# Performance work log

Measured on AMD Instinct MI355X. Metric: run time of the kernel, lower is better.

Reference implementation:

```python
import math
import jax
import jax.numpy as jnp
from jax import lax
import numpy as np

D_MODEL = 1024
BATCH = 4
SEQ = 8192
DEPTH = 2

HEAD_DIM = 64
GRID_W = 64
NEG_INF = -1e30

MLA_HEADS = 4
MLA_NOPE = 64
MLA_ROPE = 32
MLA_V = 64
Q_LORA = 256
KV_LORA = 128
ROPE_THETA = 10000.0
Q_BLOCK = 128

SWA_HEADS = 4
SWA_KV_HEADS = 2
SWA_HALF = 128

NA_HEADS = 4
NA_KH_MAX = 8
NA_KW = 16

DIL_CONFIGS = ((128, 1), (512, 4), (2048, 16))
DIL_GROUPS = 3
DIL_HEADS = 4

T5_BUCKETS = 32
T5_MAX_DIST = 1024
T5_HEADS = SWA_HEADS + DIL_GROUPS * DIL_HEADS

N_BRANCH = 4
BRANCH_W = 256
D_FF = 4 * D_MODEL
PLE_DIM = 256

SPLIT_WIDTHS = (Q_LORA, KV_LORA, MLA_ROPE,
                SWA_HEADS * HEAD_DIM, SWA_KV_HEADS * HEAD_DIM, SWA_KV_HEADS * HEAD_DIM,
                3 * NA_HEADS * HEAD_DIM, 3 * DIL_GROUPS * DIL_HEADS * HEAD_DIM,
                N_BRANCH * D_MODEL)
IN_COLS = sum(SPLIT_WIDTHS)


def layer_norm(x, g, b, eps=1e-5):
    xf = x.astype(jnp.float32)
    mu = xf.mean(-1, keepdims=True)
    var = jnp.square(xf - mu).mean(-1, keepdims=True)
    y = (xf - mu) * lax.rsqrt(var + eps) * g.astype(jnp.float32) + b.astype(jnp.float32)
    return y.astype(x.dtype)


def rms_norm(x, g, eps=1e-6):
    xf = x.astype(jnp.float32)
    y = xf * lax.rsqrt(jnp.mean(jnp.square(xf), -1, keepdims=True) + eps) * g.astype(jnp.float32)
    return y.astype(x.dtype)


def rope(x, positions):
    half = x.shape[-1] // 2
    inv = ROPE_THETA ** (-jnp.arange(half, dtype=jnp.float32) / half)
    ang = positions.astype(jnp.float32)[:, None] * inv[None, :]
    shape = (ang.shape[0],) + (1,) * (x.ndim - 3) + (half,)
    cos, sin = jnp.cos(ang).reshape(shape), jnp.sin(ang).reshape(shape)
    x1, x2 = x[..., :half].astype(jnp.float32), x[..., half:].astype(jnp.float32)
    return jnp.concatenate([x1 * cos - x2 * sin, x1 * sin + x2 * cos], -1).astype(x.dtype)


def t5_bucket(rel):
    nb = T5_BUCKETS // 2
    max_exact = nb // 2
    n = jnp.abs(rel)
    large = max_exact + (jnp.log(jnp.maximum(n, 1).astype(jnp.float32) / max_exact)
                         / math.log(T5_MAX_DIST / max_exact) * (nb - max_exact)).astype(jnp.int32)
    large = jnp.minimum(large, nb - 1)
    return jnp.where(rel > 0, nb, 0) + jnp.where(n < max_exact, n, large)


def band_offsets(half):
    return jnp.arange(3 * half)[None, :] - half - jnp.arange(half)[:, None]


def banded_attention(q, k, v, half, bias, sink=None):
    bsz, L, hk, g, dh = q.shape
    nb = -(-L // half)
    lp = nb * half
    q = jnp.pad(q, ((0, 0), (0, lp - L), (0, 0), (0, 0), (0, 0)))
    kv_pad = ((0, 0), (half, lp - L + half), (0, 0), (0, 0))

    def windows(t):
        tb = jnp.pad(t, kv_pad).reshape(bsz, nb + 2, half, hk, dh)
        return jnp.concatenate([tb[:, :-2], tb[:, 1:-1], tb[:, 2:]], axis=2)

    kw, vw = windows(k), windows(v)
    qb = q.reshape(bsz, nb, half, hk, g, dh)
    s = jnp.einsum('bnqhgd,bnkhd->bnhgqk', qb, kw).astype(jnp.float32) * dh ** -0.5
    s = s + bias.astype(jnp.float32)
    rel = band_offsets(half)
    kpos = jnp.arange(nb)[:, None] * half - half + jnp.arange(3 * half)[None, :]
    mask = (jnp.abs(rel) <= half)[None] & ((kpos >= 0) & (kpos < L))[:, None, :]
    s = jnp.where(mask[None, :, None, None], s, NEG_INF)
    m = s.max(-1)
    if sink is not None:
        sk = sink.astype(jnp.float32)[:, :, None]
        m = jnp.maximum(m, sk)
    e = jnp.exp(s - m[..., None])
    den = e.sum(-1)
    if sink is not None:
        den = den + jnp.exp(sk - m)
    pr = (e / den[..., None]).astype(v.dtype)
    o = jnp.einsum('bnhgqk,bnkhd->bnqhgd', pr, vw).reshape(bsz, lp, hk, g, dh)[:, :L]
    lse = (m + jnp.log(den)).transpose(0, 1, 4, 2, 3).reshape(bsz, lp, hk, g)[:, :L]
    return o, lse


def mla_attention(cq_in, ckv_in, kr_in, g_q, w_uq, g_kv, w_ukv, positions):
    bsz, S, _ = cq_in.shape
    q = (rms_norm(cq_in, g_q) @ w_uq).reshape(bsz, S, MLA_HEADS, MLA_NOPE + MLA_ROPE)
    q_nope, q_rope = q[..., :MLA_NOPE], rope(q[..., MLA_NOPE:], positions)
    kv = (rms_norm(ckv_in, g_kv) @ w_ukv).reshape(bsz, S, MLA_HEADS, MLA_NOPE + MLA_V)
    k_nope, v = kv[..., :MLA_NOPE], kv[..., MLA_NOPE:]
    k_rope = rope(kr_in, positions)
    scale = (MLA_NOPE + MLA_ROPE) ** -0.5
    nq = S // Q_BLOCK

    def to_blocks(t):
        return jnp.moveaxis(t.reshape(bsz, nq, Q_BLOCK, *t.shape[2:]), 1, 0)

    def block(args):
        qn, qr = args
        s = (jnp.einsum('bqhd,bkhd->bhqk', qn, k_nope)
             + jnp.einsum('bqhr,bkr->bhqk', qr, k_rope)).astype(jnp.float32) * scale
        pr = jax.nn.softmax(s, axis=-1).astype(v.dtype)
        return jnp.einsum('bhqk,bkhd->bqhd', pr, v)

    o = lax.map(block, (to_blocks(q_nope), to_blocks(q_rope)))
    return jnp.moveaxis(o, 0, 1).reshape(bsz, S, MLA_HEADS * MLA_V)


def neighborhood_attention(q, k, v, rpb):
    bsz, S, H, dh = q.shape
    rows = S // GRID_W
    kh = min(NA_KH_MAX, rows)
    q = q.reshape(bsz, rows, GRID_W, H, dh)
    k = k.reshape(bsz, rows, GRID_W, H, dh)
    v = v.reshape(bsz, rows, GRID_W, H, dh)
    r = jnp.arange(rows)
    row_idx = jnp.clip(r - kh // 2, 0, rows - kh)[:, None] + jnp.arange(kh)[None, :]
    kr = jnp.take(k, row_idx, axis=1)
    vr = jnp.take(v, row_idx, axis=1)
    c = jnp.arange(GRID_W)
    col_start = jnp.clip(c - NA_KW // 2, 0, GRID_W - NA_KW)
    col_ok = (c[None, :] >= col_start[:, None]) & (c[None, :] < col_start[:, None] + NA_KW)
    dr = row_idx - r[:, None] + (NA_KH_MAX - 1)
    dc = jnp.clip(c[None, :] - c[:, None], -(NA_KW - 1), NA_KW - 1) + (NA_KW - 1)
    bias = rpb[:, dr[:, None, :, None], dc[None, :, None, :]]
    s = jnp.einsum('brchd,brawhd->brhcaw', q, kr).astype(jnp.float32) * dh ** -0.5
    s = s + bias.astype(jnp.float32).transpose(1, 0, 2, 3, 4)[None]
    s = jnp.where(col_ok[:, None, :], s, NEG_INF)
    pr = jax.nn.softmax(s.reshape(bsz, rows, H, GRID_W, kh * GRID_W), axis=-1)
    pr = pr.reshape(s.shape).astype(v.dtype)
    o = jnp.einsum('brhcaw,brawhd->brchd', pr, vr)
    return o.reshape(bsz, S, H * dh)


def dilated_attention(q, k, v, rel_bias):
    bsz, S, _, H, dh = q.shape
    outs, lses = [], []
    for g, (window, r) in enumerate(DIL_CONFIGS):
        half = window // (2 * r)
        L = S // r

        def fold(t):
            return t.reshape(bsz, L, r, *t.shape[2:]).swapaxes(1, 2).reshape(bsz * r, L, *t.shape[2:])

        def unfold(t):
            return t.reshape(bsz, r, L, *t.shape[2:]).swapaxes(1, 2).reshape(bsz, S, *t.shape[2:])

        lo = SWA_HEADS + g * DIL_HEADS
        bias = rel_bias[t5_bucket(band_offsets(half) * r)][..., lo:lo + DIL_HEADS]
        bias = bias.transpose(2, 0, 1)[:, None]
        o, lse = banded_attention(fold(q[:, :, g])[:, :, :, None], fold(k[:, :, g]),
                                  fold(v[:, :, g]), half, bias)
        outs.append(unfold(o[:, :, :, 0]))
        lses.append(unfold(lse[:, :, :, 0]))
    w = jax.nn.softmax(jnp.stack(lses), axis=0)
    o = jnp.einsum('gbsh,gbshd->bshd', w, jnp.stack(outs).astype(jnp.float32))
    return o.reshape(bsz, S, H * dh).astype(q.dtype)


def setup_inputs(seed: int = 0) -> dict:
    key = jax.random.key(seed)
    ks = jax.random.split(key, 22)
    beta = (8 * DEPTH) ** -0.25

    def nrm(k, shape, scale):
        return jax.random.normal(k, shape, jnp.float32) * scale

    L = DEPTH
    return {
        'x': nrm(ks[0], (BATCH, SEQ, D_MODEL), 1.0),
        'p': nrm(ks[1], (DEPTH, BATCH, SEQ, PLE_DIM), 1.0),
        'ln_emb_g': 1.0 + nrm(ks[2], (D_MODEL,), 0.02),
        'ln_emb_b': nrm(ks[3], (D_MODEL,), 0.02),
        'rel_bias': nrm(ks[4], (T5_BUCKETS, T5_HEADS), 0.2),
        'w_in': nrm(ks[5], (L, D_MODEL, IN_COLS), D_MODEL ** -0.5),
        'mla_q_norm': 1.0 + nrm(ks[6], (L, Q_LORA), 0.02),
        'mla_w_uq': nrm(ks[7], (L, Q_LORA, MLA_HEADS * (MLA_NOPE + MLA_ROPE)), Q_LORA ** -0.5),
        'mla_kv_norm': 1.0 + nrm(ks[8], (L, KV_LORA), 0.02),
        'mla_w_ukv': nrm(ks[9], (L, KV_LORA, MLA_HEADS * (MLA_NOPE + MLA_V)), KV_LORA ** -0.5),
        'swa_sink': nrm(ks[10], (L, SWA_HEADS), 1.0),
        'na_rpb': nrm(ks[11], (L, NA_HEADS, 2 * NA_KH_MAX - 1, 2 * NA_KW - 1), 0.2),
        'w_branch': nrm(ks[12], (L, N_BRANCH, BRANCH_W, D_MODEL), BRANCH_W ** -0.5),
        'w_out': nrm(ks[13], (L, D_MODEL, D_MODEL), beta * D_MODEL ** -0.5),
        'ln1_g': 1.0 + nrm(ks[14], (L, D_MODEL), 0.02),
        'ln1_b': nrm(ks[15], (L, D_MODEL), 0.02),
        'w_ff1': nrm(ks[16], (L, D_MODEL, D_FF), beta * D_MODEL ** -0.5),
        'w_ff2': nrm(ks[17], (L, D_FF, D_MODEL), beta * D_FF ** -0.5),
        'w_ple': nrm(ks[18], (L, PLE_DIM, D_MODEL), beta * PLE_DIM ** -0.5),
        'w_ple_gate': nrm(ks[19], (L, D_MODEL, D_MODEL), D_MODEL ** -0.5),
        'ln2_g': 1.0 + nrm(ks[20], (L, D_MODEL), 0.02),
        'ln2_b': nrm(ks[21], (L, D_MODEL), 0.02),
    }


def reference(x, p, ln_emb_g, ln_emb_b, rel_bias, w_in, mla_q_norm, mla_w_uq, mla_kv_norm,
              mla_w_ukv, swa_sink, na_rpb, w_branch, w_out, ln1_g, ln1_b, w_ff1, w_ff2,
              w_ple, w_ple_gate, ln2_g, ln2_b):
    bsz, S, _ = x.shape
    positions = jnp.arange(S)
    alpha = (2 * DEPTH) ** 0.25
    offsets = [int(o) for o in np.cumsum(SPLIT_WIDTHS[:-1])]
    g_swa = SWA_HEADS // SWA_KV_HEADS
    bias_swa = rel_bias[t5_bucket(band_offsets(SWA_HALF))][..., :SWA_HEADS]
    bias_swa = bias_swa.transpose(2, 0, 1).reshape(SWA_KV_HEADS, g_swa, SWA_HALF, 3 * SWA_HALF)

    h = layer_norm(x, ln_emb_g, ln_emb_b)
    for i in range(DEPTH):
        z = h @ w_in[i]
        a_q, a_kv, a_kr, b_q, b_k, b_v, c_qkv, d_qkv, gates = jnp.split(z, offsets, axis=-1)
        y_a = mla_attention(a_q, a_kv, a_kr, mla_q_norm[i], mla_w_uq[i], mla_kv_norm[i],
                            mla_w_ukv[i], positions)
        o_b, _ = banded_attention(b_q.reshape(bsz, S, SWA_KV_HEADS, g_swa, HEAD_DIM),
                                  b_k.reshape(bsz, S, SWA_KV_HEADS, HEAD_DIM),
                                  b_v.reshape(bsz, S, SWA_KV_HEADS, HEAD_DIM),
                                  SWA_HALF, bias_swa, swa_sink[i].reshape(SWA_KV_HEADS, g_swa))
        y_b = o_b.reshape(bsz, S, SWA_HEADS * HEAD_DIM)
        c = c_qkv.reshape(bsz, S, 3, NA_HEADS, HEAD_DIM)
        y_c = neighborhood_attention(c[:, :, 0], c[:, :, 1], c[:, :, 2], na_rpb[i])
        d = d_qkv.reshape(bsz, S, 3, DIL_GROUPS, DIL_HEADS, HEAD_DIM)
        y_d = dilated_attention(d[:, :, 0], d[:, :, 1], d[:, :, 2], rel_bias)
        gate = jax.nn.sigmoid(gates.reshape(bsz, S, N_BRANCH, D_MODEL))
        branches = (y_a, y_b, y_c, y_d)
        merged = gate[:, :, 0] * (branches[0] @ w_branch[i, 0])
        for n in range(1, N_BRANCH):
# ... rest of the reference not shown
```

## Files before the change

### kernel.hip

```cpp
#include <hip/hip_runtime.h>
#include <hip/hip_cooperative_groups.h>
#include <cstdio>
#include <cstdint>
namespace cg = cooperative_groups;

#define LAS __attribute__((address_space(3)))
#define DI __device__ __forceinline__
typedef unsigned short bf16_t;
typedef short bf16x8 __attribute__((ext_vector_type(8)));
typedef short s16x4 __attribute__((ext_vector_type(4)));
typedef float f32x4 __attribute__((ext_vector_type(4)));
typedef float f32x2 __attribute__((ext_vector_type(2)));
typedef float f32x16 __attribute__((ext_vector_type(16)));
typedef unsigned u32x4 __attribute__((ext_vector_type(4)));
typedef unsigned u32x2 __attribute__((ext_vector_type(2)));
typedef __bf16 bf16x2_t __attribute__((ext_vector_type(2)));

#ifndef N_LAUNCH_MODE
#define N_LAUNCH_MODE 1
#endif

constexpr int T = 32768, S = 8192, DM = 1024, FF = 4096, INC = 8096, ZC = 4096, NL = 2;
constexpr int C_AQ = 0, C_AKV = 256, C_AKR = 384, C_BQ = 416, C_BK = 672, C_BV = 800, C_CQ = 928, C_CK = 1184, C_CV = 1440,
              C_DQ = 1696, C_DK = 2464, C_DV = 3232, C_G = 4000;
// ... 234 lines not shown
    PG8_WAIT_V(6); PG8_BAR;
    for (;;) {
        const bool has_next = S_.next(ui + 1, nxt);
        const char* nA = has_next ? (const char*)g.A + S_.aoff(nxt, g) : cA; const char* nB = has_next ? (const char*)g.Bt + S_.boff(nxt, g) : cB;
        for (int t = 0; t < nt; t += 2) {
            const bool last = (t == nt - 2);
            const char* a1 = cA + (size_t)(t + 1) * kstep;
            const char* a2 = last ? nA : cA + (size_t)(t + 2) * kstep; const char* b2 = last ? nB : cB + (size_t)(t + 2) * kstep;
            const char* a3 = a2 + kstep; const char* b3 = b2 + kstep;
            PG8_LDB(B0, 0, 0); PG8_LDB(B1, 0, 1); PG8_SCHED; PG8_LDA(At, 0, 0); PG8_STAGE(PG8_SA(1, 1), a1 + hstepA, voffA);
            PG8_WAIT_V(8); PG8_WAIT_L(0); PG8_BAR; PG8_MMA(0, 0, At, B0); PG8_MMA(0, 1, At, B1); PG8_BAR; PG8_SCHED;
            PG8_LDA(At, 0, 1); PG8_STAGE(PG8_SB(0, 0), b2, voffB); PG8_STAGE(PG8_SB(0, 1), b2 + hstepB, voffB); PG8_STAGE(PG8_SA(0, 0), a2, voffA);
            PG8_WAIT_V(8); PG8_WAIT_L(0); PG8_BAR; PG8_MMA(1, 0, At, B0); PG8_MMA(1, 1, At, B1); PG8_BAR; PG8_SCHED;
            PG8_LDB(B0, 1, 0); PG8_LDB(B1, 1, 1); PG8_SCHED; PG8_LDA(At, 1, 0); PG8_STAGE(PG8_SA(0, 1), a2 + hstepA, voffA);
            PG8_WAIT_V(8); PG8_WAIT_L(0); PG8_BAR; PG8_MMA(0, 0, At, B0); PG8_MMA(0, 1, At, B1); PG8_BAR; PG8_SCHED;
            PG8_LDA(At, 1, 1); PG8_STAGE(PG8_SB(1, 0), b3, voffB); PG8_STAGE(PG8_SB(1, 1), b3 + hstepB, voffB); PG8_STAGE(PG8_SA(1, 0), a3, voffA);
            PG8_WAIT_V(8); PG8_WAIT_L(0); PG8_BAR; PG8_MMA(1, 0, At, B0); PG8_MMA(1, 1, At, B1); PG8_BAR; PG8_SCHED;
        }
        if (wr == 0) PG8_BAR;
        { const int l2 = lane_id(); E(acc, cur, wr, wc, l2 & 15, l2 >> 4); }
        if (!has_next) break;
#pragma unroll
        for (int a = 0; a < 2; ++a)
#pragma unroll
            for (int b = 0; b < 2; ++b)
#pragma unroll
                for (int m = 0; m < 4; ++m)
#pragma unroll
                    for (int n = 0; n < 2; ++n) acc[a][b][m][n] = (f32x4){0.f, 0.f, 0.f, 0.f};
        cur = nxt; cA = nA; cB = nB; ++ui;
        if (wr == 1) PG8_BAR;
    }
    PG8_WAIT_V(0);
    PG8_BAR;
#undef PG8_SA
#undef PG8_SB
#undef PG8_STAGE
#undef PG8_LDA
#undef PG8_LDB
#undef PG8_MMA
#undef PG8_WAIT_V
#undef PG8_WAIT_L
#undef PG8_BAR
#undef PG8_SCHED
}
}

struct AttnP {
    const bf16_t* ZQ; const bf16_t* QM; const bf16_t* KVM; const bf16_t* KR; bf16_t* Y; bf16_t* ZQw; float* LSE;
    const float* LUTS; const float* LUTD; const float* rpb; const float* sink; const float* COS;
};
constexpr int A_VP = 144, A_LUT = 114688, A_WSF = A_LUT + 2048, A_END = A_WSF + 2048;

template <int VAR> DI void attn_unit(LAS unsigned char* lds, const AttnP& P, const int u, const int wave_s) {
    constexpr int NKS = (VAR == 0) ? 6 : 4, QB = 1, QPW = 32 * QB;
    constexpr int A_TK = (VAR == 0) ? 128 : (VAR == 1 ? 256 : 384), NBUF = (VAR == 0) ? 2 : 1, A_KP = (VAR == 0) ? 208 : 144, NLD = A_TK / 64;
    constexpr int A_KB = 0, A_VB = NBUF * A_TK * A_KP;
    static_assert(A_VB + NBUF * A_TK * A_VP <= A_LUT, "attention tiles vs LDS map");
    int tid_ = wave_s * 64 + lane_id(); asm volatile("" : "+v"(tid_));
    const int tid = tid_, lane = tid & 63, r32 = lane & 31, hi = lane >> 5, w = __builtin_amdgcn_readfirstlane(tid >> 6);
    LAS float* LUT = (LAS float*)(lds + A_LUT);
    LAS float* WSF = (LAS float*)(lds + A_WSF) + w * 64;
    int b, h, qt, g = 0, r = 1, res = 0, L = S, j0 = 0;
    if (VAR == 0) { qt = u & 31; h = (u >> 5) & 3; b = u >> 7; j0 = 256 * qt; }
    else if (VAR == 3) { qt = u & 31; h = (u >> 5) & 3; b = u / 384; g = (u >> 7) % 3; r = (g == 0) ? 1 : (g == 1 ? 4 : 16); L = S / r; const int tpr = 32 / r; res = qt / tpr; j0 = 256 * (qt % tpr); }
    else { qt = u & 31; h = (u >> 5) & 3; b = u >> 7; j0 = 256 * qt; }
    const size_t tb = (size_t)b * S;
    const int qw = j0 + QPW * w;
    if (VAR == 1) { for (int i = tid; i < 257; i += 512) LUT[i] = P.LUTS[h * 260 + i]; }
    if (VAR == 2) { for (int i = tid; i < 465; i += 512) LUT[i] = P.rpb[h * 465 + i] * LOG2E; }
    if (VAR == 3) { for (int i = tid; i < 129; i += 512) LUT[i] = P.LUTD[(g * 4 + h) * 132 + i]; }
    bf16x8 qf[QB][NKS];
#pragma unroll
    for (int qb = 0; qb < QB; ++qb) {
        const int qi = qw + 32 * qb + r32;
        const bf16_t* qp;
        if (VAR == 0) qp = P.QM + (tb + qi) * 384 + h * 96;
        else if (VAR == 1) qp = P.ZQ + (tb + qi) * ZC + C_BQ + h * 64;
        else if (VAR == 2) qp = P.ZQ + (tb + qi) * ZC + C_CQ + h * 64;
        else qp = P.ZQ + (tb + res + (size_t)r * qi) * ZC + C_DQ + g * 256 + h * 64;
#pragma unroll
        for (int ks = 0; ks < NKS; ++ks) qf[qb][ks] = *(const bf16x8*)(qp + 16 * ks + 8 * hi);
        if (VAR == 0) {
            const float* cp = P.COS + qi * 16 + 8 * hi; const float* sp = cp + S * 16;
            const f32x4 c0 = *(const f32x4*)cp, c1 = *(const f32x4*)(cp + 4), s0 = *(const f32x4*)sp, s1 = *(const f32x4*)(sp + 4);
            const u32x4 a4 = __builtin_bit_cast(u32x4, qf[qb][4]), a5 = __builtin_bit_cast(u32x4, qf[qb][5]);
            u32x4 o4, o5;
#define ROPE2(k, ca, cb, sa, sb) { const float x1l = bf_lo(a4[k]), x1h = bf_hi(a4[k]), x2l = bf_lo(a5[k]), x2h = bf_hi(a5[k]); \
                o4[k] = cvt_pk(x1l * ca - x2l * sa, x1h * cb - x2h * sb); o5[k] = cvt_pk(x1l * sa + x2l * ca, x1h * sb + x2h * cb); }
            ROPE2(0, c0[0], c0[1], s0[0], s0[1]) ROPE2(1, c0[2], c0[3], s0[2], s0[3]) ROPE2(2, c1[0], c1[1], s1[0], s1[1]) ROPE2(3, c1[2], c1[3], s1[2], s1[3])
#undef ROPE2
            qf[qb][4] = __builtin_bit_cast(bf16x8, o4); qf[qb][5] = __builtin_bit_cast(bf16x8, o5);
        }
    }
    int NT, kfirst;
    if (VAR == 0) { NT = S / A_TK; kfirst = 0; }
    else if (VAR == 1) { NT = 2; kfirst = j0 - 128; }
    else if (VAR == 2) { const int f = min(max(4 * qt - 4, 0), 120); NT = 2; kfirst = 64 * f; }
    else { NT = 1; kfirst = j0 - 64; }
    float m_run[QB], l_run[QB];
    f32x16 o[QB][2];
#pragma unroll
    for (int qb = 0; qb < QB; ++qb) {
        m_run[qb] = (VAR == 0) ? 0.f : -1e30f; l_run[qb] = 0.f;
        if (VAR == 1) { m_run[qb] = P.sink[h] * LOG2E; l_run[qb] = (hi == 0) ? 1.0f : 0.0f; }
#pragma unroll
        for (int i = 0; i < 16; ++i) { o[qb][0][i] = 0.f; o[qb][1][i] = 0.f; }
    }
    const float c2 = 0.125f * LOG2E;
    const int qrow = (qw >> 6), qc = (qw & 63) + r32;
    const int r0 = min(max(qrow - 4, 0), 120), cs = min(max(qc - 8, 0), 48);
    const int srow = tid >> 3, sch = tid & 7, srow2 = tid >> 2, sch2 = tid & 3;
    u32x4 kreg[NLD], vreg[NLD], rreg;
    auto load_tile = [&](int t) {
#pragma unroll
        for (int i = 0; i < NLD; ++i) {
            const int kidx = kfirst + A_TK * t + srow + 64 * i;
            if (VAR == 0) {
                const bf16_t* kp = P.KVM + (tb + kidx) * 512 + h * 128 + sch * 8;
                kreg[i] = *(const u32x4*)kp; vreg[i] = *(const u32x4*)(kp + 64);
            } else if (VAR == 1) {
                const int kc = min(max(kidx, 0), S - 1); const bf16_t* base = P.ZQ + (tb + kc) * ZC + (h >> 1) * 64 + sch * 8;
                kreg[i] = *(const u32x4*)(base + C_BK); vreg[i] = *(const u32x4*)(base + C_BV);
            } else if (VAR == 2) {
                const int kc = min(kidx, S - 1); const bf16_t* base = P.ZQ + (tb + kc) * ZC + h * 64 + sch * 8;
                kreg[i] = *(const u32x4*)(base + C_CK); vreg[i] = *(const u32x4*)(base + C_CV);
            } else {
                const int kc = min(max(kidx, 0), L - 1); const bf16_t* base = P.ZQ + (tb + res + (size_t)r * kc) * ZC + g * 256 + h * 64 + sch * 8;
                kreg[i] = *(const u32x4*)(base + C_DK); vreg[i] = *(const u32x4*)(base + C_DV);
            }
        }
        if (VAR == 0) rreg = *(const u32x4*)(P.KR + (tb + kfirst + A_TK * t + srow2) * 32 + sch2 * 8);
    };
    auto store_tile = [&](int buf) {
#pragma unroll
        for (int i = 0; i < NLD; ++i) {
            *(LAS u32x4*)(lds + A_KB + buf * A_TK * A_KP + (srow + 64 * i) * A_KP + sch * 16) = kreg[i];
            *(LAS u32x4*)(lds + A_VB + buf * A_TK * A_VP + (srow + 64 * i) * A_VP + sch * 16) = vreg[i];
        }
        if (VAR == 0) *(LAS u32x4*)(lds + A_KB + buf * A_TK * A_KP + srow2 * A_KP + 128 + sch2 * 16) = rreg;
    };
    load_tile(0); store_tile(0);
    __syncthreads();
    const int tq = lane & 15, tq_q = tq >> 2, tq_p = tq & 3, blk = (lane >> 4) & 1;
    float mxt[QB];
    if (VAR == 0) {
#pragma unroll
        for (int qb = 0; qb < QB; ++qb) {
            f32x16 s0;
#pragma unroll
            for (int i = 0; i < 16; ++i) s0[i] = 0.f;
#pragma unroll
            for (int ks = 0; ks < NKS; ++ks) {
                const bf16x8 kf = *(LAS const bf16x8*)(lds + A_KB + r32 * A_KP + (16 * ks + 8 * hi) * 2);
                s0 = __builtin_amdgcn_mfma_f32_32x32x16_bf16(kf, qf[qb][ks], s0, 0, 0, 0);
            }
            float mx = s0[0];
#pragma unroll
            for (int i = 1; i < 16; ++i) mx = fmaxf(mx, s0[i]);
            m_run[qb] = xhalf_max(mx); mxt[qb] = -INFINITY;
        }
    }
    for (int t = 0; t < NT; ++t) {
        if (t + 1 < NT) load_tile(t + 1);
        const int buf = (NBUF == 2) ? (t & 1) : 0;
#pragma unroll (VAR == 0 ? 4 : 2)
        for (int sb = 0; sb < A_TK / 32; ++sb) {
            const int kb = kfirst + A_TK * t + 32 * sb;
            bool act = true;
            if (VAR == 1) act = (kb + 31 >= max(qw - 128, 0)) && (kb <= min(qw + 159, S - 1));
            if (VAR == 2) { const int kr = kb >> 6; act = (kr >= r0) && (kr < r0 + 8); }
            if (VAR == 3) act = (kb + 31 >= max(qw - 64, 0)) && (kb <= min(qw + 95, L - 1));
            if (!act) continue;
            LAS const unsigned char* Kb = lds + A_KB + buf * A_TK * A_KP + (32 * sb) * A_KP;
            LAS const unsigned char* Vb = lds + A_VB + buf * A_TK * A_VP + (32 * sb) * A_VP;
            f32x16 s[QB];
#pragma unroll
            for (int qb = 0; qb < QB; ++qb)
#pragma unroll
                for (int i = 0; i < 16; ++i) s[qb][i] = (VAR == 0) ? -m_run[qb] : 0.f;
#pragma unroll
            for (int ks = 0; ks < NKS; ++ks) {
                const bf16x8 kf = *(LAS const bf16x8*)(Kb + r32 * A_KP + (16 * ks + 8 * hi) * 2);
#pragma unroll
                for (int qb = 0; qb < QB; ++qb) s[qb] = __builtin_amdgcn_mfma_f32_32x32x16_bf16(kf, qf[qb][ks], s[qb], 0, 0, 0);
            }
            bf16x8 pf[QB][2];
#pragma unroll
            for (int qb = 0; qb < QB; ++qb) {
                if (VAR == 1 || VAR == 3) {
                    const int HALFW = (VAR == 1) ? 128 : 64, LL = (VAR == 1) ? S : L;
                    const int qpos = qw + r32;
#pragma unroll
                    for (int i = 0; i < 16; ++i) {
                        const int kp = kb + crow(i, hi), rel = kp - qpos;
                        const bool ok = (rel >= -HALFW) && (rel <= HALFW) && (kp >= 0) && (kp < LL);
                        const int idx = min(max(rel + HALFW, 0), 2 * HALFW);
                        s[qb][i] = ok ? (s[qb][i] * c2 + LUT[idx]) : -INFINITY;
                    }
                }
                if (VAR == 2) {
                    const int dr = (kb >> 6) - qrow + 7;
#pragma unroll
                    for (int i = 0; i < 16; ++i) {
                        const int ck = (kb & 63) + crow(i, hi), d = ck - qc;
                        const bool ok = (ck >= cs) && (ck < cs + 16);
                        const int idx = dr * 31 + min(max(d + 15, 0), 30);
                        s[qb][i] = ok ? (s[qb][i] * c2 + LUT[idx]) : -INFINITY;
                    }
                }
                float mx = s[qb][0];
#pragma unroll
                for (int i = 1; i < 16; ++i) mx = fmaxf(mx, s[qb][i]);
                if (VAR == 0) mxt[qb] = fmaxf(mxt[qb], mx);
                else {
                mx = xhalf_max(mx);
                const float mnew = fmaxf(m_run[qb], mx);
                if (__any(mnew != m_run[qb])) {
                    const float al = __builtin_amdgcn_exp2f(m_run[qb] - mnew);
// ... 289 lines not shown
              const bf16_t* ZQ = (const bf16_t*)(ws + WS_Z); float* RSTD = (float*)(ws + WS_RSTD); bf16_t* KR = (bf16_t*)(ws + WS_KR);
              const float* COS = (const float*)(ws + WS_ROPE); const float* SIN = COS + S * 16;
              pg8::StaticOrder so; so.init(T, 512, G, bid); pg8::Unit uu;
              for (int i = 0; so.tile(i, uu); ++i) {
                  const int ch = lane & 7;
#pragma unroll 1
                  for (int it = 0; it < 4; ++it) {
                      const int m = uu.pm * 256 + wave * 32 + it * 8 + (lane >> 3);
                      const bf16_t* zr = ZQ + (size_t)m * ZC;
                      float sq = 0.f, sk = 0.f;
#pragma unroll
                      for (int j = 0; j < 4; ++j) { const u32x4 q = *(const u32x4*)(zr + C_AQ + ch * 32 + 8 * j);
                          sq += bf_lo(q.x) * bf_lo(q.x) + bf_hi(q.x) * bf_hi(q.x) + bf_lo(q.y) * bf_lo(q.y) + bf_hi(q.y) * bf_hi(q.y)
                              + bf_lo(q.z) * bf_lo(q.z) + bf_hi(q.z) * bf_hi(q.z) + bf_lo(q.w) * bf_lo(q.w) + bf_hi(q.w) * bf_hi(q.w); }
#pragma unroll
                      for (int j = 0; j < 2; ++j) { const u32x4 q = *(const u32x4*)(zr + C_AKV + ch * 16 + 8 * j);
                          sk += bf_lo(q.x) * bf_lo(q.x) + bf_hi(q.x) * bf_hi(q.x) + bf_lo(q.y) * bf_lo(q.y) + bf_hi(q.y) * bf_hi(q.y)
                              + bf_lo(q.z) * bf_lo(q.z) + bf_hi(q.z) * bf_hi(q.z) + bf_lo(q.w) * bf_lo(q.w) + bf_hi(q.w) * bf_hi(q.w); }
                      sq += shx<1>(sq); sk += shx<1>(sk); sq += shx<2>(sq); sk += shx<2>(sk); sq += shx<4>(sq); sk += shx<4>(sk);
                      if (ch == 0) { RSTD[(size_t)m * 2] = 1.0f / sqrtf(sq * (1.f / 256.f) + 1e-6f); RSTD[(size_t)m * 2 + 1] = 1.0f / sqrtf(sk * (1.f / 128.f) + 1e-6f); }
                      if (ch < 4 && uu.pn == 0) {
                          const int pos = m & (S - 1);
                          const u32x2 a1 = *(const u32x2*)(zr + C_AKR + 4 * ch), a2 = *(const u32x2*)(zr + C_AKR + 16 + 4 * ch);
                          const f32x4 c = *(const f32x4*)(COS + pos * 16 + 4 * ch), sn = *(const f32x4*)(SIN + pos * 16 + 4 * ch);
                          const float x10 = bf_lo(a1.x), x11 = bf_hi(a1.x), x12 = bf_lo(a1.y), x13 = bf_hi(a1.y), x20 = bf_lo(a2.x), x21 = bf_hi(a2.x), x22 = bf_lo(a2.y), x23 = bf_hi(a2.y);
                          u32x2 o1, o2;
                          o1.x = cvt_pk(x10 * c.x - x20 * sn.x, x11 * c.y - x21 * sn.y); o1.y = cvt_pk(x12 * c.z - x22 * sn.z, x13 * c.w - x23 * sn.w);
                          o2.x = cvt_pk(x10 * sn.x + x20 * c.x, x11 * sn.y + x21 * c.y); o2.y = cvt_pk(x12 * sn.z + x22 * c.z, x13 * sn.w + x23 * c.w);
                          *(u32x2*)(KR + (size_t)m * 32 + 4 * ch) = o1; *(u32x2*)(KR + (size_t)m * 32 + 16 + 4 * ch) = o2;
                      }
                  }
              }
              asm volatile("s_waitcnt vmcnt(0)" ::: "memory");
              __syncthreads();
            }
            asm volatile("" ::: "memory");
            { unsigned char* ws = TABWS();
              pg8::Gemm g{(const bf16_t*)(ws + WS_Z) + C_AQ, (const bf16_t*)(ws + W_UQ), ZC, 256}; pg8::StaticOrder so; so.init(T, 512, GRIDX, BIDX);
              pg8::EpiStore<0> E{(bf16_t*)(ws + WS_QM), 384, 384, (const float*)(ws + WS_RSTD), 2, 0.10206207261596575f * LOG2E};
              pg8::gemm_phase(lds, g, so, E, wave_s); }
            asm volatile("" ::: "memory");
            { unsigned char* ws = TABWS();
              pg8::Gemm g{(const bf16_t*)(ws + WS_Z) + C_AKV, (const bf16_t*)(ws + W_UKV), ZC, 256}; pg8::StaticOrder so; so.init(T, 512, GRIDX, BIDX);
              pg8::EpiStore<0> E{(bf16_t*)(ws + WS_KVM), 512, 512, (const float*)(ws + WS_RSTD) + 1, 2, 1.0f};
              pg8::gemm_phase(lds, g, so, E, wave_s); }
        }
        SEAM(P0 + 1);
        PHASE(P0 + 2) {
            unsigned char* ws = TABWS(); const int G = GRIDX, bid = BIDX;
            bf16_t* ZQ = (bf16_t*)(ws + WS_Z);
            AttnP AP{ZQ, (const bf16_t*)(ws + WS_QM), (const bf16_t*)(ws + WS_KVM), (const bf16_t*)(ws + WS_KR), (bf16_t*)(ws + WS_Y), ZQ, (float*)(ws + WS_LSE),
                     (const float*)(ws + WS_LUTS), (const float*)(ws + WS_LUTD), TABF(11) + (size_t)l * 4 * 465, TABF(10) + l * 4, (const float*)(ws + WS_ROPE)};
            const int xq = bid & 7, jq = bid >> 3, Gq = (G + 7 - xq) >> 3;
            for (int j = jq; j < 64; j += Gq) attn_unit<0>(lds, AP, xq * 64 + j, wave_s);
            for (int j = jq; j < 64; j += Gq) attn_unit<1>(lds, AP, xq * 64 + j, wave_s);
            for (int j = jq; j < 64; j += Gq) attn_unit<2>(lds, AP, xq * 64 + j, wave_s);
            for (int j = jq; j < 192; j += Gq) attn_unit<3>(lds, AP, xq * 192 + j, wave_s);
        }
        SEAM(P0 + 2);
        PHASE(P0 + 3) {
            TIDS
            unsigned char* ws = TABWS();
            const bf16_t* ZQ = (const bf16_t*)(ws + WS_Z); const float* LSE = (const float*)(ws + WS_LSE); bf16_t* Y = (bf16_t*)(ws + WS_Y);
            for (int i = gt; i < T * 32; i += NGT) {
                const int m = i >> 5, hh = (i >> 3) & 3, ch = i & 7;
                const float l0 = LSE[(size_t)m * 12 + hh], l1 = LSE[(size_t)m * 12 + 4 + hh], l2 = LSE[(size_t)m * 12 + 8 + hh];
                const float mx = fmaxf(l0, fmaxf(l1, l2));
                float w0 = __builtin_amdgcn_exp2f(l0 - mx), w1 = __builtin_amdgcn_exp2f(l1 - mx), w2 = __builtin_amdgcn_exp2f(l2 - mx);
                const float inv = 1.0f / (w0 + w1 + w2); w0 *= inv; w1 *= inv; w2 *= inv;
                const bf16_t* zp = ZQ + (size_t)m * ZC + C_DQ + hh * 64 + ch * 8;
                const u32x4 a0 = *(const u32x4*)zp, a1 = *(const u32x4*)(zp + 256), a2 = *(const u32x4*)(zp + 512);
                u32x4 o;
                o.x = cvt_pk(w0 * bf_lo(a0.x) + w1 * bf_lo(a1.x) + w2 * bf_lo(a2.x), w0 * bf_hi(a0.x) + w1 * bf_hi(a1.x) + w2 * bf_hi(a2.x));
                o.y = cvt_pk(w0 * bf_lo(a0.y) + w1 * bf_lo(a1.y) + w2 * bf_lo(a2.y), w0 * bf_hi(a0.y) + w1 * bf_hi(a1.y) + w2 * bf_hi(a2.y));
                o.z = cvt_pk(w0 * bf_lo(a0.z) + w1 * bf_lo(a1.z) + w2 * bf_lo(a2.z), w0 * bf_hi(a0.z) + w1 * bf_hi(a1.z) + w2 * bf_hi(a2.z));
                o.w = cvt_pk(w0 * bf_lo(a0.w) + w1 * bf_lo(a1.w) + w2 * bf_lo(a2.w), w0 * bf_hi(a0.w) + w1 * bf_hi(a1.w) + w2 * bf_hi(a2.w));
                *(u32x4*)(Y + (size_t)m * DM + 768 + hh * 64 + ch * 8) = o;
            }
        }
        SEAM(P0 + 3);
        PHASE(P0 + 4) {
            unsigned char* ws = TABWS();
            pg8::Gemm g{(const bf16_t*)(ws + WS_HB), (const bf16_t*)(ws + W_G), DM, DM}; pg8::StaticOrder so; so.init(T, ZC, GRIDX, BIDX);
            pg8::EpiStore<1> E{(bf16_t*)(ws + WS_Z), ZC, ZC, nullptr, 0, 1.0f};
            pg8::gemm_phase(lds, g, so, E, wave_s);
        }
        SEAM(P0 + 4);
        PHASE(P0 + 5) {
            unsigned char* ws = TABWS();
            pg8::Gemm g{(const bf16_t*)(ws + WS_Y), (const bf16_t*)(ws + W_B), DM, 256}; pg8::MergeOrder mo; mo.s.init(T, DM, GRIDX, BIDX);
            pg8::EpiMerge E{(bf16_t*)(ws + WS_MG), (const bf16_t*)(ws + WS_Z)};
            pg8::gemm_phase(lds, g, mo, E, wave_s);
        }
        SEAM(P0 + 5);
        PHASE(P0 + 6) {
            unsigned char* ws = TABWS();
            pg8::Gemm g{(const bf16_t*)(ws + WS_MG), (const bf16_t*)(ws + W_OUT), DM, DM}; pg8::StaticOrder so; so.init(T, DM, GRIDX, BIDX);
            float* Hout = TABOUT();
            pg8::EpiResid<false> E{l == 0 ? TABF(0) : (const float*)Hout, Hout, nullptr, (const float*)(ws + WS_STATS), l == 0 ? TABF(2) : TABF(20) + (l - 1) * DM, l == 0 ? TABF(3) : TABF(21) + (l - 1) * DM};
            pg8::gemm_phase(lds, g, so, E, wave_s);
        }
        SEAM(P0 + 6);
        PHASE(P0 + 7) {
            TIDS
            unsigned char* ws = TABWS(); float* H = TABOUT(); bf16_t* HB = (bf16_t*)(ws + WS_HB); const float* gg = TABF(14) + l * DM; const float* bb = TABF(15) + l * DM;
            float* ST = (float*)(ws + WS_STATS);
            for (int m = gw * 8; m < T; m += NGW * 8) ln_rows<8>(H + (size_t)m * DM, nullptr, HB + (size_t)m * DM, ST + (size_t)m * 2, gg, bb, lane);
// ... 65 lines not shown
```

Baseline: 4.602 ms.

## Software-pipeline MLA attention tile: overlap QK MFMA with exp and double-buffer tiles

For the MLA variant, the inner loop is replaced by a hand-scheduled tile routine. It computes the next 32-key score block's MFMAs interleaved with the exp2 of the current block, using sched_barriers to pin the order. K/V tile loads alternate between two register sets and two LDS buffers, with explicit waitcnt+barrier, so global loads overlap compute. Online-softmax max tracking is replaced with a fixed offset plus rare rescaling when the running sum grows large, which relies on numeric range assumptions.

Measured after the change: 4.565 ms. About the same (-0.8%).

```diff
diff --git a/kernel.hip b/kernel.hip
--- a/kernel.hip
+++ b/kernel.hip
@@ -419,10 +419,113 @@
             m_run[qb] = xhalf_max(mx); mxt[qb] = -INFINITY;
         }
     }
+    f32x16 negm;
+#pragma unroll
+    for (int i = 0; i < 16; ++i) negm[i] = -m_run[0];
+    u32x4 kregB[NLD], vregB[NLD], rregB;
+    auto load_tileB = [&](int t) {
+#pragma unroll
+        for (int i = 0; i < NLD; ++i) {
+            const bf16_t* kp = P.KVM + (tb + kfirst + A_TK * t + srow + 64 * i) * 512 + h * 128 + sch * 8;
+            kregB[i] = *(const u32x4*)kp; vregB[i] = *(const u32x4*)(kp + 64);
+        }
+        rregB = *(const u32x4*)(P.KR + (tb + kfirst + A_TK * t + srow2) * 32 + sch2 * 8);
+    };
+    auto store_tileB = [&](int buf) {
+#pragma unroll
+        for (int i = 0; i < NLD; ++i) {
+            *(LAS u32x4*)(lds + A_KB + buf * A_TK * A_KP + (srow + 64 * i) * A_KP + sch * 16) = kregB[i];
+            *(LAS u32x4*)(lds + A_VB + buf * A_TK * A_VP + (srow + 64 * i) * A_VP + sch * 16) = vregB[i];
+        }
+        *(LAS u32x4*)(lds + A_KB + buf * A_TK * A_KP + srow2 * A_KP + 128 + sch2 * 16) = rregB;
+    };
+    auto mla_tile = [&](const int buf) {
+#define SBAR0() __builtin_amdgcn_sched_barrier(0)
+#define PINV(x) asm volatile("" : "+v"(x))
+#define EXPS(v, i0, i1, i2) do { v[i0] = __builtin_amdgcn_exp2f(v[i0]); v[i1] = __builtin_amdgcn_exp2f(v[i1]); v[i2] = __builtin_amdgcn_exp2f(v[i2]); } while (0)
+#define EXP2S(v, i0, i1) do { v[i0] = __builtin_amdgcn_exp2f(v[i0]); v[i1] = __builtin_amdgcn_exp2f(v[i1]); } while (0)
+            LAS const unsigned char* Kt = lds + A_KB + buf * A_TK * A_KP + r32 * A_KP + 16 * hi;
+            LAS const unsigned char* Vt = lds + A_VB + buf * A_TK * A_VP + (4 * hi + tq_q) * A_VP + (16 * blk + 4 * tq_p) * 2;
+            bf16x8 kf[NKS];
+#pragma unroll
+            for (int ks = 0; ks < NKS; ++ks) kf[ks] = *(LAS const bf16x8*)(Kt + 32 * ks);
+            f32x16 sc = negm, sn;
+#pragma unroll
+            for (int ks = 0; ks < NKS; ++ks) sc = __builtin_amdgcn_mfma_f32_32x32x16_bf16(kf[ks], qf[0][ks], sc, 0, 0, 0);
+            SBAR0();
+#pragma unroll
+            for (int sb = 0; sb < A_TK / 32; ++sb) {
+                bf16x8 vf[2][2];
+#pragma unroll
+                for (int d0 = 0; d0 < 2; ++d0)
+#pragma unroll
+                    for (int ss = 0; ss < 2; ++ss) {
+                        LAS const unsigned char* vp = Vt + (32 * sb + 16 * ss) * A_VP + 64 * d0;
+                        const s16x4 lo = __builtin_amdgcn_ds_read_tr16_b64_v4i16((LAS s16x4*)vp);
+                        const s16x4 hh = __builtin_amdgcn_ds_read_tr16_b64_v4i16((LAS s16x4*)(vp + 8 * A_VP));
+                        vf[d0][ss] = (bf16x8){lo[0], lo[1], lo[2], lo[3], hh[0], hh[1], hh[2], hh[3]};
+                    }
+                if (sb + 1 < A_TK / 32) {
+#pragma unroll
+                    for (int ks = 0; ks < NKS; ++ks) kf[ks] = *(LAS const bf16x8*)(Kt + (32 * (sb + 1)) * A_KP + 32 * ks);
+                }
+                SBAR0();
+                if (sb + 1 < A_TK / 32) {
+                    sn = __builtin_amdgcn_mfma_f32_32x32x16_bf16(kf[0], qf[0][0], negm, 0, 0, 0); EXPS(sc, 0, 1, 2); PINV(sc); SBAR0();
+                    sn = __builtin_amdgcn_mfma_f32_32x32x16_bf16(kf[1], qf[0][1], sn, 0, 0, 0);   EXPS(sc, 3, 4, 5); PINV(sc); SBAR0();
+                    sn = __builtin_amdgcn_mfma_f32_32x32x16_bf16(kf[2], qf[0][2], sn, 0, 0, 0);   EXPS(sc, 6, 7, 8); PINV(sc); SBAR0();
+                    sn = __builtin_amdgcn_mfma_f32_32x32x16_bf16(kf[3], qf[0][3], sn, 0, 0, 0);   EXPS(sc, 9, 10, 11); PINV(sc); SBAR0();
+                    sn = __builtin_amdgcn_mfma_f32_32x32x16_bf16(kf[4], qf[0][4], sn, 0, 0, 0);   EXP2S(sc, 12, 13); PINV(sc); SBAR0();
+                    sn = __builtin_amdgcn_mfma_f32_32x32x16_bf16(kf[5], qf[0][5], sn, 0, 0, 0);   EXP2S(sc, 14, 15); PINV(sc); SBAR0();
+                } else {
+#pragma unroll
+                    for (int i = 0; i < 16; ++i) sc[i] = __builtin_amdgcn_exp2f(sc[i]);
+                    SBAR0();
+                }
+                u32x4 pw0, pw1;
+                pw0.x = cvt_pk(sc[0], sc[1]); pw0.y = cvt_pk(sc[2], sc[3]); pw0.z = cvt_pk(sc[4], sc[5]); pw0.w = cvt_pk(sc[6], sc[7]);
+                pw1.x = cvt_pk(sc[8], sc[9]); pw1.y = cvt_pk(sc[10], sc[11]); pw1.z = cvt_pk(sc[12], sc[13]); pw1.w = cvt_pk(sc[14], sc[15]);
+                const bf16x8 pfa = __builtin_bit_cast(bf16x8, pw0), pfb = __builtin_bit_cast(bf16x8, pw1);
+                SBAR0();
+                float ps = l_run[0];
+                o[0][0] = __builtin_amdgcn_mfma_f32_32x32x16_bf16(pfa, vf[0][0], o[0][0], 0, 0, 0); ps += sc[0]; ps += sc[1]; ps += sc[2]; ps += sc[3]; PINV(ps); SBAR0();
+                o[0][1] = __builtin_amdgcn_mfma_f32_32x32x16_bf16(pfa, vf[1][0], o[0][1], 0, 0, 0); ps += sc[4]; ps += sc[5]; ps += sc[6]; ps += sc[7]; PINV(ps); SBAR0();
+                o[0][0] = __builtin_amdgcn_mfma_f32_32x32x16_bf16(pfb, vf[0][1], o[0][0], 0, 0, 0); ps += sc[8]; ps += sc[9]; ps += sc[10]; ps += sc[11]; PINV(ps); SBAR0();
+                o[0][1] = __builtin_amdgcn_mfma_f32_32x32x16_bf16(pfb, vf[1][1], o[0][1], 0, 0, 0); ps += sc[12]; ps += sc[13]; ps += sc[14]; ps += sc[15]; PINV(ps);
+                l_run[0] = ps;
+                if (sb + 1 < A_TK / 32) sc = sn;
+                SBAR0();
+            }
+#undef SBAR0
+#undef PINV
+#undef EXPS
+#undef EXP2S
+            if (__any(l_run[0] > 1.8446744e19f)) {
+                const float dn = 5.421010862427522e-20f;
+                l_run[0] *= dn;
+#pragma unroll
+                for (int i = 0; i < 16; ++i) { o[0][0][i] *= dn; o[0][1][i] *= dn; negm[i] -= 64.0f; }
+            }
+    };
+#define LDS_BAR() asm volatile("s_waitcnt lgkmcnt(0)\n\ts_barrier" ::: "memory")
+    if constexpr (VAR == 0) {
+        load_tile(1);
+        for (int t = 0; t < NT; t += 2) {
+            if (t + 2 < NT) load_tileB(t + 2);
+            mla_tile(0);
+            store_tile(1);
+            LDS_BAR();
+            if (t + 3 < NT) load_tile(t + 3);
+            mla_tile(1);
+            if (t + 2 < NT) store_tileB(0);
+            LDS_BAR();
+        }
+    } else
     for (int t = 0; t < NT; ++t) {
         if (t + 1 < NT) load_tile(t + 1);
         const int buf = (NBUF == 2) ? (t & 1) : 0;
-#pragma unroll (VAR == 0 ? 4 : 2)
+        if constexpr (VAR == 0) { mla_tile(buf); } else
+#pragma unroll 2
         for (int sb = 0; sb < A_TK / 32; ++sb) {
             const int kb = kfirst + A_TK * t + 32 * sb;
             bool act = true;
```

## Restructure MLA attention with direct global-to-LDS loads and two query blocks per wave

Applied to the files above, without the earlier changes.

The MLA attention branch now processes two 32-row query blocks per wave, which halves the number of work units and lets each K fragment read be reused across both blocks. K/V tiles are fetched with global_load_lds DMA into a new swizzled LDS layout instead of going through registers. V is read with transposed LDS reads. The score loop is hand-scheduled so the exp2 of the current sub-block is interleaved with the QK MFMAs of the next one. Softmax is simplified to a fixed max with occasional rescaling. The aim is to cut register staging and LDS bank conflicts and to keep the MFMA pipe busy, at the cost of higher register pressure and fragile inline assembly.

Result: faster. 4.503 ms (-2.2%).

```diff
diff --git a/kernel.hip b/kernel.hip
--- a/kernel.hip
+++ b/kernel.hip
@@ -310,17 +310,24 @@
 };
 constexpr int A_VP = 144, A_LUT = 114688, A_WSF = A_LUT + 2048, A_END = A_WSF + 2048;
 
+DI void glds16(const void* gsrc, unsigned lds_dst) { unsigned keep;
+    asm volatile("s_mov_b32 %0, m0\n\ts_mov_b32 m0, %2\n\ts_nop 0\n\tglobal_load_lds_dwordx4 %1, off\n\ts_mov_b32 m0, %0" : "=&s"(keep) : "v"(gsrc), "s"(lds_dst) : "memory"); }
+DI void glds16s(unsigned voff, const void* sbase, unsigned lds_dst) { unsigned keep;
+    const unsigned long long sb = (unsigned long long)sbase;
+    const unsigned blo = __builtin_amdgcn_readfirstlane((unsigned)sb), bhi = __builtin_amdgcn_readfirstlane((unsigned)(sb >> 32));
+    const unsigned long long sbu = ((unsigned long long)bhi << 32) | blo;
+    asm volatile("s_mov_b32 %0, m0\n\ts_mov_b32 m0, %3\n\ts_nop 0\n\tglobal_load_lds_dwordx4 %1, %2\n\ts_mov_b32 m0, %0" : "=&s"(keep) : "v"(voff), "s"(sbu), "s"(lds_dst) : "memory"); }
 template <int VAR> DI void attn_unit(LAS unsigned char* lds, const AttnP& P, const int u, const int wave_s) {
-    constexpr int NKS = (VAR == 0) ? 6 : 4, QB = 1, QPW = 32 * QB;
+    constexpr int NKS = (VAR == 0) ? 6 : 4, QB = (VAR == 0) ? 2 : 1, QPW = 32 * QB;
     constexpr int A_TK = (VAR == 0) ? 128 : (VAR == 1 ? 256 : 384), NBUF = (VAR == 0) ? 2 : 1, A_KP = (VAR == 0) ? 208 : 144, NLD = A_TK / 64;
-    constexpr int A_KB = 0, A_VB = NBUF * A_TK * A_KP;
-    static_assert(A_VB + NBUF * A_TK * A_VP <= A_LUT, "attention tiles vs LDS map");
+    constexpr int A_KB = 0, A_VB = (VAR == 0) ? 2 * 24576 : NBUF * A_TK * A_KP;
+    static_assert(A_VB + ((VAR == 0) ? 2 * 16384 : NBUF * A_TK * A_VP) <= A_LUT, "attention tiles vs LDS map");
     int tid_ = wave_s * 64 + lane_id(); asm volatile("" : "+v"(tid_));
     const int tid = tid_, lane = tid & 63, r32 = lane & 31, hi = lane >> 5, w = __builtin_amdgcn_readfirstlane(tid >> 6);
     LAS float* LUT = (LAS float*)(lds + A_LUT);
     LAS float* WSF = (LAS float*)(lds + A_WSF) + w * 64;
     int b, h, qt, g = 0, r = 1, res = 0, L = S, j0 = 0;
-    if (VAR == 0) { qt = u & 31; h = (u >> 5) & 3; b = u >> 7; j0 = 256 * qt; }
+    if (VAR == 0) { qt = u & 15; h = (u >> 4) & 3; b = u >> 6; j0 = 512 * qt; }
     else if (VAR == 3) { qt = u & 31; h = (u >> 5) & 3; b = u / 384; g = (u >> 7) % 3; r = (g == 0) ? 1 : (g == 1 ? 4 : 16); L = S / r; const int tpr = 32 / r; res = qt / tpr; j0 = 256 * (qt % tpr); }
     else { qt = u & 31; h = (u >> 5) & 3; b = u >> 7; j0 = 256 * qt; }
     const size_t tb = (size_t)b * S;
@@ -398,7 +405,25 @@
         }
         if (VAR == 0) *(LAS u32x4*)(lds + A_KB + buf * A_TK * A_KP + srow2 * A_KP + 128 + sch2 * 16) = rreg;
     };
-    load_tile(0); store_tile(0);
+    const unsigned lds_base = (unsigned)(size_t)lds;
+    const unsigned dl_k = (unsigned)((lane & 31) * 1024 + (lane >> 5) * 16), dl_r = (unsigned)((lane & 31) * 64 + (lane >> 5) * 16),
+                   dl_v = (unsigned)((lane >> 3) * 1024 + (((lane & 7) ^ ((lane >> 3) & 7)) << 4));
+    auto dma_tile = [&](int t, int buf) {
+        const size_t krow0 = tb + kfirst + A_TK * t;
+#pragma unroll
+        for (int q = 0; q < 3; ++q) {
+            const int i = w + 8 * q, sbk = i / 6, cp = i % 6;
+            const unsigned dst = (unsigned)__builtin_amdgcn_readfirstlane((int)(lds_base + A_KB + buf * 24576 + (sbk * 12 + 2 * cp) * 512));
+            if (cp < 4) glds16s(dl_k, P.KVM + (krow0 + 32 * sbk) * 512 + h * 128 + 16 * cp, dst);
+            else        glds16s(dl_r, P.KR + (krow0 + 32 * sbk) * 32 + 16 * (cp - 4), dst);
+        }
+#pragma unroll
+        for (int q = 0; q < 2; ++q) {
+            const int j = w + 8 * q;
+            glds16s(dl_v, P.KVM + (krow0 + 8 * j) * 512 + h * 128 + 64, (unsigned)__builtin_amdgcn_readfirstlane((int)(lds_base + A_VB + buf * 16384 + j * 1024)));
+        }
+    };
+    if constexpr (VAR == 0) { dma_tile(0, 0); asm volatile("s_waitcnt vmcnt(0)" ::: "memory"); } else { load_tile(0); store_tile(0); }
     __syncthreads();
     const int tq = lane & 15, tq_q = tq >> 2, tq_p = tq & 3, blk = (lane >> 4) & 1;
     float mxt[QB];
@@ -410,7 +435,7 @@
             for (int i = 0; i < 16; ++i) s0[i] = 0.f;
 #pragma unroll
             for (int ks = 0; ks < NKS; ++ks) {
-                const bf16x8 kf = *(LAS const bf16x8*)(lds + A_KB + r32 * A_KP + (16 * ks + 8 * hi) * 2);
+                const bf16x8 kf = *(LAS const bf16x8*)(lds + A_KB + ((2 * ks + hi) * 32 + r32) * 16);
                 s0 = __builtin_amdgcn_mfma_f32_32x32x16_bf16(kf, qf[qb][ks], s0, 0, 0, 0);
             }
             float mx = s0[0];
@@ -419,10 +444,99 @@
             m_run[qb] = xhalf_max(mx); mxt[qb] = -INFINITY;
         }
     }
+    f32x16 negm;
+#pragma unroll
+    for (int i = 0; i < 16; ++i) negm[i] = -fmaxf(m_run[0], m_run[QB - 1]);
+    auto mla_tile = [&](const int buf) {
+#define SBAR0() __builtin_amdgcn_sched_barrier(0)
+#define PINV(x) asm volatile("" : "+v"(x))
+#define EX(v, i) v[i] = __builtin_amdgcn_exp2f(v[i])
+            LAS const unsigned char* Kt = lds + A_KB + buf * 24576 + (hi * 32 + r32) * 16;
+            LAS const unsigned char* Vt = lds + A_VB + buf * 16384 + (4 * hi + tq_q) * 128 + 8 * (tq_p & 1);
+            const int vsw = (4 * hi + tq_q) & 7, vch = 2 * blk + (tq_p >> 1);
+            f32x16 sc0 = negm, sc1 = negm, sn0, sn1;
+#pragma unroll
+            for (int ks = 0; ks < NKS; ++ks) {
+                const bf16x8 kfx = *(LAS const bf16x8*)(Kt + 1024 * ks);
+                sc0 = __builtin_amdgcn_mfma_f32_32x32x16_bf16(kfx, qf[0][ks], sc0, 0, 0, 0);
+                sc1 = __builtin_amdgcn_mfma_f32_32x32x16_bf16(kfx, qf[1][ks], sc1, 0, 0, 0);
+            }
+            SBAR0();
+#pragma unroll
+            for (int sb = 0; sb < A_TK / 32; ++sb) {
+                if (sb + 1 < A_TK / 32) {
+                    LAS const unsigned char* Kn = Kt + (sb + 1) * 6144;
+                    bf16x8 k0 = *(LAS const bf16x8*)(Kn), k1 = *(LAS const bf16x8*)(Kn + 1024), k2 = *(LAS const bf16x8*)(Kn + 2048);
+                    SBAR0();
+                    sn0 = __builtin_amdgcn_mfma_f32_32x32x16_bf16(k0, qf[0][0], negm, 0, 0, 0); EX(sc0, 0); EX(sc0, 1); EX(sc0, 2); PINV(sc0); SBAR0();
+                    sn1 = __builtin_amdgcn_mfma_f32_32x32x16_bf16(k0, qf[1][0], negm, 0, 0, 0); EX(sc1, 0); EX(sc1, 1); EX(sc1, 2); PINV(sc1); SBAR0();
+                    k0 = *(LAS const bf16x8*)(Kn + 3072);
+                    sn0 = __builtin_amdgcn_mfma_f32_32x32x16_bf16(k1, qf[0][1], sn0, 0, 0, 0);  EX(sc0, 3); EX(sc0, 4); EX(sc0, 5); PINV(sc0); SBAR0();
+                    sn1 = __builtin_amdgcn_mfma_f32_32x32x16_bf16(k1, qf[1][1], sn1, 0, 0, 0);  EX(sc1, 3); EX(sc1, 4); EX(sc1, 5); PINV(sc1); SBAR0();
+                    k1 = *(LAS const bf16x8*)(Kn + 4096);
+                    sn0 = __builtin_amdgcn_mfma_f32_32x32x16_bf16(k2, qf[0][2], sn0, 0, 0, 0);  EX(sc0, 6); EX(sc0, 7); EX(sc0, 8); PINV(sc0); SBAR0();
+                    sn1 = __builtin_amdgcn_mfma_f32_32x32x16_bf16(k2, qf[1][2], sn1, 0, 0, 0);  EX(sc1, 6); EX(sc1, 7); EX(sc1, 8); PINV(sc1); SBAR0();
+                    k2 = *(LAS const bf16x8*)(Kn + 5120);
+                    sn0 = __builtin_amdgcn_mfma_f32_32x32x16_bf16(k0, qf[0][3], sn0, 0, 0, 0);  EX(sc0, 9); EX(sc0, 10); EX(sc0, 11); PINV(sc0); SBAR0();
+                    sn1 = __builtin_amdgcn_mfma_f32_32x32x16_bf16(k0, qf[1][3], sn1, 0, 0, 0);  EX(sc1, 9); EX(sc1, 10); EX(sc1, 11); PINV(sc1); SBAR0();
+                    sn0 = __builtin_amdgcn_mfma_f32_32x32x16_bf16(k1, qf[0][4], sn0, 0, 0, 0);  EX(sc0, 12); EX(sc0, 13); PINV(sc0); SBAR0();
+                    sn1 = __builtin_amdgcn_mfma_f32_32x32x16_bf16(k1, qf[1][4], sn1, 0, 0, 0);  EX(sc1, 12); EX(sc1, 13); PINV(sc1); SBAR0();
+                    sn0 = __builtin_amdgcn_mfma_f32_32x32x16_bf16(k2, qf[0][5], sn0, 0, 0, 0);  EX(sc0, 14); EX(sc0, 15); PINV(sc0); SBAR0();
+                    sn1 = __builtin_amdgcn_mfma_f32_32x32x16_bf16(k2, qf[1][5], sn1, 0, 0, 0);  EX(sc1, 14); EX(sc1, 15); PINV(sc1); SBAR0();
+                } else {
+#pragma unroll
+                    for (int i = 0; i < 16; ++i) { EX(sc0, i); EX(sc1, i); }
+                    SBAR0();
+                }
+                u32x4 pa0, pa1, pb0, pb1;
+                pa0.x = cvt_pk(sc0[0], sc0[1]); pa0.y = cvt_pk(sc0[2], sc0[3]); pa0.z = cvt_pk(sc0[4], sc0[5]); pa0.w = cvt_pk(sc0[6], sc0[7]);
+                pa1.x = cvt_pk(sc0[8], sc0[9]); pa1.y = cvt_pk(sc0[10], sc0[11]); pa1.z = cvt_pk(sc0[12], sc0[13]); pa1.w = cvt_pk(sc0[14], sc0[15]);
+                pb0.x = cvt_pk(sc1[0], sc1[1]); pb0.y = cvt_pk(sc1[2], sc1[3]); pb0.z = cvt_pk(sc1[4], sc1[5]); pb0.w = cvt_pk(sc1[6], sc1[7]);
+                pb1.x = cvt_pk(sc1[8], sc1[9]); pb1.y = cvt_pk(sc1[10], sc1[11]); pb1.z = cvt_pk(sc1[12], sc1[13]); pb1.w = cvt_pk(sc1[14], sc1[15]);
+                const bf16x8 pf00 = __builtin_bit_cast(bf16x8, pa0), pf01 = __builtin_bit_cast(bf16x8, pa1), pf10 = __builtin_bit_cast(bf16x8, pb0), pf11 = __builtin_bit_cast(bf16x8, pb1);
+                float ps0 = l_run[0], ps1 = l_run[1];
+#pragma unroll
+                for (int d0 = 0; d0 < 2; ++d0)
+#pragma unroll
+                    for (int ss = 0; ss < 2; ++ss) {
+                        LAS const unsigned char* vp = Vt + (32 * sb + 16 * ss) * 128 + (((4 * d0 + vch) ^ vsw) << 4);
+                        const s16x4 lo = __builtin_amdgcn_ds_read_tr16_b64_v4i16((LAS s16x4*)vp);
+                        const s16x4 hh = __builtin_amdgcn_ds_read_tr16_b64_v4i16((LAS s16x4*)(vp + 8 * 128));
+                        const bf16x8 vfx = (bf16x8){lo[0], lo[1], lo[2], lo[3], hh[0], hh[1], hh[2], hh[3]};
+                        o[0][d0] = __builtin_amdgcn_mfma_f32_32x32x16_bf16(ss == 0 ? pf00 : pf01, vfx, o[0][d0], 0, 0, 0);
+                        o[1][d0] = __builtin_amdgcn_mfma_f32_32x32x16_bf16(ss == 0 ? pf10 : pf11, vfx, o[1][d0], 0, 0, 0);
+                        const int q4 = 4 * (2 * d0 + ss);
+                        ps0 += sc0[q4]; ps0 += sc0[q4 + 1]; ps0 += sc0[q4 + 2]; ps0 += sc0[q4 + 3];
+                        ps1 += sc1[q4]; ps1 += sc1[q4 + 1]; ps1 += sc1[q4 + 2]; ps1 += sc1[q4 + 3];
+                    }
+                l_run[0] = ps0; l_run[1] = ps1;
+                if (sb + 1 < A_TK / 32) { sc0 = sn0; sc1 = sn1; }
+                SBAR0();
+            }
+#undef SBAR0
+#undef PINV
+#undef EX
+            if (__any(fmaxf(l_run[0], l_run[1]) > 1.8446744e19f)) {
+                const float dn = 5.421010862427522e-20f;
+                l_run[0] *= dn; l_run[1] *= dn;
+#pragma unroll
+                for (int i = 0; i < 16; ++i) { o[0][0][i] *= dn; o[0][1][i] *= dn; o[1][0][i] *= dn; o[1][1][i] *= dn; negm[i] -= 64.0f; }
+            }
+    };
+#define LDS_BAR() asm volatile("s_waitcnt lgkmcnt(0)\n\ts_barrier" ::: "memory")
+    if constexpr (VAR == 0) {
+        for (int t = 0; t < NT; ++t) {
+            if (t + 1 < NT) dma_tile(t + 1, (t + 1) & 1);
+            mla_tile(t & 1);
+            asm volatile("s_waitcnt vmcnt(0)" ::: "memory");
+            LDS_BAR();
+        }
+    } else
     for (int t = 0; t < NT; ++t) {
         if (t + 1 < NT) load_tile(t + 1);
         const int buf = (NBUF == 2) ? (t & 1) : 0;
-#pragma unroll (VAR == 0 ? 4 : 2)
+        if constexpr (VAR == 0) { mla_tile(buf); } else
+#pragma unroll 2
         for (int sb = 0; sb < A_TK / 32; ++sb) {
             const int kb = kfirst + A_TK * t + 32 * sb;
             bool act = true;
@@ -818,7 +932,7 @@
             AttnP AP{ZQ, (const bf16_t*)(ws + WS_QM), (const bf16_t*)(ws + WS_KVM), (const bf16_t*)(ws + WS_KR), (bf16_t*)(ws + WS_Y), ZQ, (float*)(ws + WS_LSE),
                      (const float*)(ws + WS_LUTS), (const float*)(ws + WS_LUTD), TABF(11) + (size_t)l * 4 * 465, TABF(10) + l * 4, (const float*)(ws + WS_ROPE)};
             const int xq = bid & 7, jq = bid >> 3, Gq = (G + 7 - xq) >> 3;
-            for (int j = jq; j < 64; j += Gq) attn_unit<0>(lds, AP, xq * 64 + j, wave_s);
+            for (int j = jq; j < 32; j += Gq) attn_unit<0>(lds, AP, xq * 32 + j, wave_s);
             for (int j = jq; j < 64; j += Gq) attn_unit<1>(lds, AP, xq * 64 + j, wave_s);
             for (int j = jq; j < 64; j += Gq) attn_unit<2>(lds, AP, xq * 64 + j, wave_s);
             for (int j = jq; j < 192; j += Gq) attn_unit<3>(lds, AP, xq * 192 + j, wave_s);
```
